# Kernel optimization log

Hardware: AMD Instinct MI355X
Metric: run time of the kernel (lower is better)

Reference implementation:

```python
"""Hybrid decoder block: parallel head groups (S5 diagonal state-space group + short gated convolution group)
sharing one combined input projection and one output projection, followed by a squared-ReLU MLP.
Every sub-layer uses sandwich RMSNorm (pre-norm on its input, post-norm on its output before the residual add).

Inputs:
  x: (BATCH, SEQ, D_MODEL) float32 residual stream
  per-layer parameters stacked on a leading DEPTH axis (see setup_inputs)
Output:
  (BATCH, SEQ, D_MODEL)
"""
import math
import jax, jax.numpy as jnp
from jax import lax

D_MODEL = 1024
BATCH = 8
SEQ = 8192
DEPTH = 1

D_MIX = D_MODEL
D_SSM = D_MIX // 2
D_CONV = D_MIX - D_SSM
SSM_GROUP = 16
N_SSM_GROUPS = D_SSM // SSM_GROUP
SSM_STATE = 64
CONV_WIDTH = 3
D_IN_PROJ = D_SSM + 3 * D_CONV
D_FF = 4 * D_MODEL
RMS_EPS = 1e-6
DT_MIN = 1e-3
DT_MAX = 1e-1


def rms_norm(x, g):
    xf = x.astype(jnp.float32)
    y = xf * lax.rsqrt(jnp.mean(xf * xf, axis=-1, keepdims=True) + RMS_EPS)
    return (y * g.astype(jnp.float32)).astype(x.dtype)


def _scan_combine(e1, e2):
    a1r, a1i, b1r, b1i = e1
    a2r, a2i, b2r, b2i = e2
    ar = a2r * a1r - a2i * a1i
    ai = a2r * a1i + a2i * a1r
    br = a2r * b1r - a2i * b1i + b2r
    bi = a2r * b1i + a2i * b1r + b2i
    return (ar, ai, br, bi)


def s5_group_mixer(u, lam_re, lam_im, log_dt, b_re, b_im, c_re, c_im, d_skip, w_glu):
    """u: (B, L, D_SSM). Each 16-channel group drives one 64-dim complex diagonal state (MIMO)."""
    bsz, seq, _ = u.shape
    uf = u.astype(jnp.float32).reshape(bsz, seq, N_SSM_GROUPS, SSM_GROUP)
    lr = lam_re.astype(jnp.float32)
    li = lam_im.astype(jnp.float32)
    dt = jnp.exp(log_dt.astype(jnp.float32))[:, None]
    mag = jnp.exp(lr * dt)
    abr = mag * jnp.cos(li * dt)
    abi = mag * jnp.sin(li * dt)
    nr, ni = abr - 1.0, abi
    den = lr * lr + li * li
    coef_r = (nr * lr + ni * li) / den
    coef_i = (ni * lr - nr * li) / den
    br_ = b_re.astype(jnp.float32)
    bi_ = b_im.astype(jnp.float32)
    bbar_r = coef_r[..., None] * br_ - coef_i[..., None] * bi_
    bbar_i = coef_r[..., None] * bi_ + coef_i[..., None] * br_
    bu_r = jnp.einsum('blgh,gph->blgp', uf, bbar_r)
    bu_i = jnp.einsum('blgh,gph->blgp', uf, bbar_i)
    a_r = jnp.broadcast_to(abr, bu_r.shape)
    a_i = jnp.broadcast_to(abi, bu_i.shape)
    _, _, xr, xi = lax.associative_scan(_scan_combine, (a_r, a_i, bu_r, bu_i), axis=1)
    y = (jnp.einsum('blgp,ghp->blgh', xr, c_re.astype(jnp.float32))
         - jnp.einsum('blgp,ghp->blgh', xi, c_im.astype(jnp.float32)))
    y = y + d_skip.astype(jnp.float32) * uf
    y = jax.nn.gelu(y.reshape(bsz, seq, D_SSM))
    y = y * jax.nn.sigmoid(y @ w_glu.astype(jnp.float32))
    return y.astype(u.dtype)


def short_conv_mixer(h, b_gate, c_gate, conv_w):
    """y = B * causal_depthwise_conv3(C * h); h, b_gate, c_gate: (B, L, D_CONV); conv_w: (3, D_CONV)."""
    z = c_gate * h
    zp = jnp.pad(z, ((0, 0), (CONV_WIDTH - 1, 0), (0, 0)))
    conv = (conv_w[0] * zp[:, :-2] + conv_w[1] * zp[:, 1:-1] + conv_w[2] * zp[:, 2:])
    return b_gate * conv


def setup_inputs(seed: int = 0) -> dict:
    key = jax.random.key(seed)
    ks = jax.random.split(key, 24)
    f32 = jnp.float32
    L = DEPTH
    x = jax.random.normal(ks[0], (BATCH, SEQ, D_MODEL), f32)

    def gain(k, n):
        return 1.0 + 0.01 * jax.random.normal(k, (L, n), f32)

    n_idx = jnp.arange(SSM_STATE, dtype=f32)
    lam_re = -0.5 + 0.01 * jax.random.normal(ks[1], (L, N_SSM_GROUPS, SSM_STATE), f32)
    lam_im = math.pi * n_idx + 0.01 * jax.random.normal(ks[2], (L, N_SSM_GROUPS, SSM_STATE), f32)
    log_dt = jax.random.uniform(ks[3], (L, N_SSM_GROUPS), f32, math.log(DT_MIN), math.log(DT_MAX))
    b_scale = (2.0 * SSM_GROUP) ** -0.5
    c_scale = (2.0 * SSM_STATE) ** -0.5
    return {
        "x": x,
        "g_pre_mix": gain(ks[4], D_MODEL),
        "w_in": jax.random.normal(ks[5], (L, D_MODEL, D_IN_PROJ), f32) * D_MODEL ** -0.5,
        "lam_re": lam_re,
        "lam_im": lam_im,
        "log_dt": log_dt,
        "b_re": jax.random.normal(ks[6], (L, N_SSM_GROUPS, SSM_STATE, SSM_GROUP), f32) * b_scale,
        "b_im": jax.random.normal(ks[7], (L, N_SSM_GROUPS, SSM_STATE, SSM_GROUP), f32) * b_scale,
        "c_re": jax.random.normal(ks[8], (L, N_SSM_GROUPS, SSM_GROUP, SSM_STATE), f32) * c_scale,
        "c_im": jax.random.normal(ks[9], (L, N_SSM_GROUPS, SSM_GROUP, SSM_STATE), f32) * c_scale,
        "d_skip": jax.random.normal(ks[10], (L, N_SSM_GROUPS, SSM_GROUP), f32),
        "w_glu": jax.random.normal(ks[11], (L, D_SSM, D_SSM), f32) * D_SSM ** -0.5,
        "conv_w": jax.random.normal(ks[12], (L, CONV_WIDTH, D_CONV), f32) * CONV_WIDTH ** -0.5,
        "g_ssm_out": gain(ks[13], D_SSM),
        "g_conv_out": gain(ks[14], D_CONV),
        "w_out": jax.random.normal(ks[15], (L, D_MIX, D_MODEL), f32) * D_MIX ** -0.5,
        "g_post_mix": gain(ks[16], D_MODEL),
        "g_pre_mlp": gain(ks[17], D_MODEL),
        "w_up": jax.random.normal(ks[18], (L, D_MODEL, D_FF), f32) * D_MODEL ** -0.5,
        "w_down": jax.random.normal(ks[19], (L, D_FF, D_MODEL), f32) * D_FF ** -0.5,
        "g_post_mlp": gain(ks[20], D_MODEL),
    }


def reference(x, g_pre_mix, w_in, lam_re, lam_im, log_dt, b_re, b_im, c_re, c_im, d_skip,
              w_glu, conv_w, g_ssm_out, g_conv_out, w_out, g_post_mix, g_pre_mlp, w_up,
              w_down, g_post_mlp):
    for i in range(DEPTH):
        hn = rms_norm(x, g_pre_mix[i])
        proj = hn @ w_in[i]
        u_ssm = proj[..., :D_SSM]
        h_conv = proj[..., D_SSM:D_SSM + D_CONV]
        b_gate = proj[..., D_SSM + D_CONV:D_SSM + 2 * D_CONV]
        c_gate = proj[..., D_SSM + 2 * D_CONV:]
        y_ssm = s5_group_mixer(u_ssm, lam_re[i], lam_im[i], log_dt[i], b_re[i], b_im[i],
                               c_re[i], c_im[i], d_skip[i], w_glu[i])
        y_conv = short_conv_mixer(h_conv, b_gate, c_gate, conv_w[i])
        y = jnp.concatenate([rms_norm(y_ssm, g_ssm_out[i]),
                             rms_norm(y_conv, g_conv_out[i])], axis=-1)
        x = x + rms_norm(y @ w_out[i], g_post_mix[i])
        hn = rms_norm(x, g_pre_mlp[i])
        m = jnp.square(jax.nn.relu(hn @ w_up[i])) @ w_down[i]
        x = x + rms_norm(m, g_post_mlp[i])
    return x
```

## Files before the change

### kernel.hip

```cpp
#define MK_MULTI 0
#include <hip/hip_runtime.h>
namespace pg8 {
#define PG8_LAS __attribute__((address_space(3)))
typedef unsigned short bf16_t;
typedef short bf16x8 __attribute__((ext_vector_type(8)));
typedef float f32x4 __attribute__((ext_vector_type(4)));
typedef unsigned u32x4 __attribute__((ext_vector_type(4)));
constexpr int BM = 256, BK = 64, HALF = 128, HTB = HALF * BK * 2  , STAGE_BYTES = 8 * HTB, NXCD = 8, WGM = 8;

__host__ __device__ __forceinline__ int lds_byte(int r, int c) { const int st = (r >> 4) * 2 + (c >> 5), rr = r & 15, cc = c & 31, ob = rr * 64 + cc * 2; return st * 1024 + (ob ^ (((ob >> 9) & 1) << 5)); }
__host__ __device__ __forceinline__ void stage_rc(int b, int& R, int& C) { const int st = b / 1024, sb = b % 1024, swz = sb ^ (((sb >> 9) & 1) << 5); R = (st >> 1) * 16 + swz / 64; C = (st & 1) * 32 + (swz % 64) / 2; }
__host__ __device__ __forceinline__ int perm32(int rho) { const int n = rho >> 4, i = rho & 15; return 8 * (i >> 2) + 4 * n + (i & 3); }

struct Unit { int pm, pn; };
struct Gemm { const bf16_t* A; const bf16_t* Bt; int M, N, K; };

struct StaticOrder {
    int nM, nN, nwg, G, c, nx, rev;
    __host__ __device__ void init(int M, int N, int G_, int c_, int nx_ = NXCD, int rev_ = 0) { nM = M / BM; nN = N / BM; nwg = nM * nN; G = G_; c = c_; nx = nx_; rev = (rev_ && nwg % G_ == 0) ? 1 : 0; }
    __host__ __device__ bool next(int i, Unit& u) const {
        const long L = (long)(rev ? (nwg / G - 1 - i) : i) * G + c; if (L >= nwg || L < 0) return false;
        int wgid = (int)L; { const int q = nwg / nx, r = nwg % nx, xcd = wgid % nx, off = wgid / nx; wgid = (xcd < r ? xcd * (q + 1) : r * (q + 1) + (xcd - r) * q) + off; }
        const int nig = WGM * nN, gid = wgid / nig, fm = gid * WGM, gsz = (nM - fm) < WGM ? (nM - fm) : WGM;
        u.pm = fm + ((wgid % nig) % gsz); u.pn = (wgid % nig) / gsz; return true;
// ... 403 lines not shown
                const double lrdt = lr * dt, lidt = li * dt;
                const double mag = exp(lrdt); double ang = lidt; ang -= 6.283185307179586476925 * rint(ang * 0.15915494309189533577);
                const double a1r = mag * cos(ang), a1i = mag * sin(ang);
                double pjr = 1.0, pji = 0.0, pqr = 1.0, pqi = 0.0;
                for (int k = 0; k < j; ++k) { const double t = pjr * a1r - pji * a1i; pji = pjr * a1i + pji * a1r; pjr = t; }
                for (int k = 0; k < 15 - j; ++k) { const double t = pqr * a1r - pqi * a1i; pqi = pqr * a1i + pqi * a1r; pqr = t; }
                const double p1r = pjr * a1r - pji * a1i, p1i = pjr * a1i + pji * a1r;
                shpow[(jj * 3 + 0) * 64 + p] = make_float2((float)pjr, (float)pji); shpow[(jj * 3 + 1) * 64 + p] = make_float2((float)pqr, (float)pqi); shpow[(jj * 3 + 2) * 64 + p] = make_float2((float)p1r, (float)p1i);
                if (jj == 0) {
                    const double nr = a1r - 1.0, ni = a1i, den = lr * lr + li * li;
                    shcoef[p] = make_float2((float)((nr * lr + ni * li) / den), (float)((ni * lr - nr * li) / den));
                    if (jq == 0) {
                        const double s16r = p1r * pqr - p1i * pqi, s16i = p1r * pqi + p1i * pqr;
                        double br = s16r, bi = s16i;
#pragma unroll
                        for (int k = 0; k < 6; ++k) { const double t = br * br - bi * bi; bi = 2.0 * br * bi; br = t; }
                        TSC[g * 64 + p] = make_float4((float)s16r, (float)s16i, (float)br, (float)bi);
                    }
                }
            }
            __syncthreads();
#pragma unroll
            for (int i = 0; i < 2; ++i) {
                const int e = tid + 512 * i;
                { const int p = e >> 4; const float2 co = shcoef[p]; const float br = b_re[g * 1024 + e], bi = b_im[g * 1024 + e]; shB[e] = make_float2(co.x * br - co.y * bi, co.x * bi + co.y * br); }
                shC[e] = make_float2(c_re[g * 1024 + e], c_im[g * 1024 + e]);
            }
            __syncthreads();
#pragma unroll
            for (int i = 0; i < 2; ++i) {
                const int e = tid + 512 * i, jj = e >> 8, hp = (e >> 4) & 15, h = e & 15, j = 4 * jq + jj; float val = 0.f;
#pragma unroll 8
                for (int p = 0; p < 64; ++p) {
                    const float2 A = shpow[(jj * 3 + 0) * 64 + p], bb = shB[p * 16 + h], cc = shC[hp * 64 + p];
                    const float tr = A.x * bb.x - A.y * bb.y, ti = A.x * bb.y + A.y * bb.x;
                    val += cc.x * tr - cc.y * ti;
                }
                if (j == 0 && hp == h) val += d_skip[g * 16 + hp];
                TKT[(size_t)g * KT_ELEMS + (h >> 3) * KT_PLANE + (1 + j) * 128 + hp * 8 + (h & 7)] = f2bf(val);
                if (jq == 0 && e < 256) TKT[(size_t)g * KT_ELEMS + (e >> 7) * KT_PLANE + (e & 127)] = 0;
            }
#pragma unroll 1
            for (int jj = 0; jj < 4; ++jj) {
                const int j = 4 * jq + jj;
#pragma unroll
                for (int i = 0; i < 4; ++i) {
                    const int e = tid + 512 * i;
                    {
                        const int h = e & 15, col = e >> 4, cidx = col >> 6, p = col & 63;
                        const float2 A = shpow[(jj * 3 + 1) * 64 + p], bb = shB[p * 16 + h];
                        const float tr = A.x * bb.x - A.y * bb.y, ti = A.x * bb.y + A.y * bb.x;
                        TWST[(size_t)g * 32768 + j * 2048 + (col >> 5) * 512 + (h >> 3) * 256 + (col & 31) * 8 + (h & 7)] = f2bf(cidx ? ti : tr);
                    }
                    {
                        const int hp = e & 15, p = (e >> 4) & 63, cidx = e >> 10;
                        const float2 A = shpow[(jj * 3 + 2) * 64 + p], cc = shC[hp * 64 + p];
                        const float tr = cc.x * A.x - cc.y * A.y, ti = cc.x * A.y + cc.y * A.x;
                        const int ni = j >> 1, n = (j & 1) * 16 + hp, kk = cidx * 4 + (p >> 4), k = p & 15;
                        TWOUT[(size_t)g * 32768 + (kk * 8 + ni) * 512 + (k >> 3) * 256 + n * 8 + (k & 7)] = f2bf(cidx ? -ti : tr);
                    }
                }
            }
            __syncthreads();
        }
    }
    {
        float* scr = (float*)(lds + wave * 8448);
        constexpr int I_IN = 16 * 64, I_GLU = 8 * 16, I_OUT = 16 * 32, I_UP = 16 * 128, I_DN = 64 * 32;
        constexpr int NITEMS = I_IN + I_GLU + I_OUT + I_UP + I_DN;
        for (int it = gw; it < NITEMS; it += NGW) {
            int r = it;
            if (r < I_IN) { transpose_item(a.in[2], 1024, 2048, (bf16_t*)(ws + WS_WIN), scr, r, lane, nullptr, true); continue; } r -= I_IN;
            if (r < I_GLU) { transpose_item(a.in[11], 512, 512, (bf16_t*)(ws + WS_WGLU), scr, r, lane); continue; } r -= I_GLU;
            if (r < I_OUT) { transpose_item(a.in[15], 1024, 1024, (bf16_t*)(ws + WS_WOUT), scr, r, lane); continue; } r -= I_OUT;
            if (r < I_UP) { transpose_item(a.in[18], 1024, 4096, (bf16_t*)(ws + WS_WUP), scr, r, lane, a.in[17]); continue; } r -= I_UP;
            transpose_item(a.in[19], 4096, 1024, (bf16_t*)(ws + WS_WDN), scr, r, lane);
        }
    }
}
__device__ __forceinline__ float pair_sum(float v) {
    v += __shfl_xor(v, 1); v += __shfl_xor(v, 2); v += __shfl_xor(v, 4); v += __shfl_xor(v, 16); v += __shfl_xor(v, 32); return v;
}
__device__ __forceinline__ void phase_xnorm(const Args& a, const Ctx& c) {
    const int tid = threadIdx.x, lane = tid & 63, wave = tid >> 6;
    const int gw = c.vb * 8 + wave, NGW = c.GV * 8;
    { float* SS = (float*)(a.ws + WS_SS) + (size_t)c.grp * M_HALF; for (int i = c.vb * 512 + tid; i < M_HALF; i += c.GV * 512) SS[i] = 0.f; }
    const float* x = a.in[0] + (size_t)c.m0 * DM; const float* gp = a.in[1]; bf16_t* HN = (bf16_t*)(c.wsg + G_HN); float* RINV = (float*)(a.ws + WS_RINV) + (size_t)c.grp * M_HALF;
    const int sub = (lane >> 3) & 1, cl = 32 * (lane >> 4) + 4 * (lane & 7);
    f32x4 gv[8];
#pragma unroll
    for (int j = 0; j < 8; ++j) gv[j] = *(const f32x4*)(gp + cl + 128 * j);
    f32x4 v[8], nx[8];
#pragma unroll
    for (int j = 0; j < 8; ++j) v[j] = __builtin_nontemporal_load((const f32x4*)(x + (size_t)(2 * gw + sub) * DM + cl + 128 * j));
    for (int pr = gw; pr < M_HALF / 2; pr += NGW) {
        const int pn = pr + NGW, r = 2 * pr;
        if (pn < M_HALF / 2) {
#pragma unroll
            for (int j = 0; j < 8; ++j) nx[j] = __builtin_nontemporal_load((const f32x4*)(x + (size_t)(2 * pn + sub) * DM + cl + 128 * j));
        }
        float ss = 0.f;
#pragma unroll
        for (int j = 0; j < 8; ++j) ss += (v[j].x * v[j].x + v[j].y * v[j].y) + (v[j].z * v[j].z + v[j].w * v[j].w);
        const float q = pair_sum(ss) * (1.f / DM) + RMS_EPS, rr = rsqrtf(q);
        if ((lane & 0x37) == 0) RINV[r + sub] = q * rr;
        bf16_t* hb = HN + (size_t)(r >> 4) * 16384 + (r & 15) * 32 + (lane >> 4) * 512 + (lane & 15) * 4;
#pragma unroll
        for (int j = 0; j < 8; ++j) {
            u32x2 o; o.x = cvt_pk_bf16(v[j].x * rr * gv[j].x, v[j].y * rr * gv[j].y); o.y = cvt_pk_bf16(v[j].z * rr * gv[j].z, v[j].w * rr * gv[j].w);
            *(u32x2*)(hb + j * 2048) = o;
        }
#pragma unroll
        for (int j = 0; j < 8; ++j) v[j] = nx[j];
    }
}

__device__ __forceinline__ f32x16 mfma32(bf16x8 a, bf16x8 b, f32x16 c) { return __builtin_amdgcn_mfma_f32_32x32x16_bf16(a, b, c, 0, 0, 0); }
__device__ __forceinline__ void phase_ssm(const Args& a, const Ctx& c, unsigned char* ldsg) {
    const int tid = threadIdx.x, lane = tid & 63, wave = __builtin_amdgcn_readfirstlane(tid >> 6);
    unsigned char* ws = a.ws;
    const bf16_t* lw = (const bf16_t*)ldsg;
    float2* shE = (float2*)(ldsg + 139776);
    const bf16_t* U3 = (const bf16_t*)(c.wsg + G_U3);
    bf16_t* YG = (bf16_t*)(c.wsg + G_YG);
    const float4* TSC = (const float4*)(ws + WS_TSC);
    const int boff = (lane >> 5) * 256 + (lane & 31) * 8;
    const int koff = (lane >> 5) * KT_PLANE + (lane & 31) * 8;
    for (int item = c.vb; item < 128; item += c.GV) {
        const int b = item >> 5, g = item & 31;
        {
            const u32x4* s0 = (const u32x4*)(ws + WS_TWST + (size_t)g * 65536); u32x4* d0 = (u32x4*)ldsg;
            const u32x4* s1 = (const u32x4*)(ws + WS_TWOUT + (size_t)g * 65536); u32x4* d1 = (u32x4*)(ldsg + 65536);
            const u32x4* s2 = (const u32x4*)(ws + WS_TKT + (size_t)g * (KT_ELEMS * 2)); u32x4* d2 = (u32x4*)(ldsg + 131072);
#pragma unroll
            for (int i = 0; i < 8; ++i) { d0[tid + 512 * i] = s0[tid + 512 * i]; d1[tid + 512 * i] = s1[tid + 512 * i]; }
            for (int i = tid; i < (KT_ELEMS * 2) / 16; i += 512) d2[i] = s2[i];
        }
        __syncthreads();
        const bf16_t* Ubg = U3 + (size_t)item * 131072;
        const bf16_t* Ul = Ubg + (lane & 31) * 256 + (lane >> 5) * 8;
        float* Sw = (float*)(c.wsg + G_SWS) + (size_t)item * 65536;
        bf16_t* Cw = (bf16_t*)(c.wsg + G_CWS) + (size_t)item * 65536;
        for (int q = 0; q < 2; ++q) {
            const int mb = wave * 2 + q;
            bf16x8 ua[16];
#pragma unroll
            for (int s = 0; s < 16; ++s) ua[s] = *(const bf16x8*)(Ul + mb * 8192 + s * 16);
#pragma unroll 1
            for (int nb = 0; nb < 4; ++nb) {
                f32x16 acc;
#pragma unroll
                for (int r = 0; r < 16; ++r) acc[r] = 0.f;
#pragma unroll
                for (int s = 0; s < 16; ++s) { const bf16x8 B = *(const bf16x8*)(lw + (s * 4 + nb) * 512 + boff); acc = mfma32(ua[s], B, acc); }
#pragma unroll
                for (int r = 0; r < 16; ++r) { const int row = (r & 3) + 8 * (r >> 2) + 4 * (lane >> 5); Sw[(size_t)(mb * 32 + row) * 128 + nb * 32 + (lane & 31)] = acc[r]; }
            }
        }
        __builtin_amdgcn_fence(__ATOMIC_RELEASE, "workgroup"); asm volatile("s_waitcnt vmcnt(0)" ::: "memory"); __builtin_amdgcn_fence(__ATOMIC_ACQUIRE, "workgroup");
        {
            const float4 sc = TSC[g * 64 + lane];
            const float* Sp = Sw + (size_t)(wave * 64) * 128 + lane;
            float sr[32], si[32];
            float xr = 0.f, xi = 0.f;
#pragma unroll 1
            for (int hb = 0; hb < 2; ++hb) {
#pragma unroll
                for (int n = 0; n < 32; ++n) { sr[n] = Sp[(hb * 32 + n) * 128]; si[n] = Sp[(hb * 32 + n) * 128 + 64]; }
#pragma unroll
                for (int n = 0; n < 32; ++n) { const float nr = sc.x * xr - sc.y * xi + sr[n], ni = sc.x * xi + sc.y * xr + si[n]; xr = nr; xi = ni; }
            }
            shE[wave * 64 + lane] = make_float2(xr, xi);
            __syncthreads();
            xr = 0.f; xi = 0.f;
            for (int v = 0; v < wave; ++v) { const float2 e = shE[v * 64 + lane]; const float nr = sc.z * xr - sc.w * xi + e.x, ni = sc.z * xi + sc.w * xr + e.y; xr = nr; xi = ni; }
            bf16_t* Cp = Cw + (size_t)(wave * 64) * 128 + lane;
#pragma unroll 1
            for (int hb = 0; hb < 2; ++hb) {
#pragma unroll
                for (int n = 0; n < 32; ++n) { sr[n] = Sp[(hb * 32 + n) * 128]; si[n] = Sp[(hb * 32 + n) * 128 + 64]; }
#pragma unroll
                for (int n = 0; n < 32; ++n) {
                    Cp[(hb * 32 + n) * 128] = f2bf(xr); Cp[(hb * 32 + n) * 128 + 64] = f2bf(xi);
                    const float nr = sc.x * xr - sc.y * xi + sr[n], ni = sc.x * xi + sc.y * xr + si[n]; xr = nr; xi = ni;
                }
            }
        }
        __builtin_amdgcn_fence(__ATOMIC_RELEASE, "workgroup"); asm volatile("s_waitcnt vmcnt(0)" ::: "memory"); __builtin_amdgcn_fence(__ATOMIC_ACQUIRE, "workgroup");
        for (int q = 0; q < 2; ++q) {
            const int mb = wave * 2 + q;
            bf16x8 ua[16], ca[8];
#pragma unroll
            for (int s = 0; s < 16; ++s) ua[s] = *(const bf16x8*)(Ul + mb * 8192 + s * 16);
#pragma unroll
            for (int kk = 0; kk < 8; ++kk) ca[kk] = *(const bf16x8*)(Cw + (size_t)(mb * 32 + (lane & 31)) * 128 + kk * 16 + (lane >> 5) * 8);
#pragma unroll 1
            for (int ni = 0; ni < 8; ++ni) {
                f32x16 acc;
#pragma unroll
                for (int r = 0; r < 16; ++r) acc[r] = 0.f;
#pragma unroll
                for (int s = 0; s < 16; ++s) if (s <= 2 * ni + 1) { const bf16x8 B = *(const bf16x8*)(lw + 65536 + (2 * ni - s + 1) * 128 + koff); acc = mfma32(ua[s], B, acc); }
#pragma unroll
                for (int kk = 0; kk < 8; ++kk) { const bf16x8 B = *(const bf16x8*)(lw + 32768 + (kk * 8 + ni) * 512 + boff); acc = mfma32(ca[kk], B, acc); }
                const int tau = 2 * ni + ((lane & 31) >> 4), hp = lane & 15;
#pragma unroll
                for (int r = 0; r < 16; ++r) {
                    const int row = (r & 3) + 8 * (r >> 2) + 4 * (lane >> 5);
                    const int tl = (mb * 32 + row) * 16 + tau;
                    YG[((size_t)(b * SEQ + tl)) * 512 + g * 16 + hp] = f2bf(gelu_tanh(acc[r]));
                }
            }
        }
        __syncthreads();
    }
}

__device__ __forceinline__ void unpack8(const u32x4 w, float (&f)[8]) { f[0] = bf_lo(w.x); f[1] = bf_hi(w.x); f[2] = bf_lo(w.y); f[3] = bf_hi(w.y); f[4] = bf_lo(w.z); f[5] = bf_hi(w.z); f[6] = bf_lo(w.w); f[7] = bf_hi(w.w); }
__device__ __forceinline__ u32x4 pack8(const float (&f)[8]) { u32x4 w; w.x = cvt_pk_bf16(f[0], f[1]); w.y = cvt_pk_bf16(f[2], f[3]); w.z = cvt_pk_bf16(f[4], f[5]); w.w = cvt_pk_bf16(f[6], f[7]); return w; }
__device__ __forceinline__ void phase_mix(const Args& a, const Ctx& c) {
    const int tid = threadIdx.x, lane = tid & 63, wave = tid >> 6;
    const int gw = c.vb * 8 + wave, NGW = c.GV * 8;
    const bf16_t* P = (const bf16_t*)(c.wsg + G_PROJ); bf16_t* YCAT = (bf16_t*)(c.wsg + G_YCAT); const float* SS = (const float*)(a.ws + WS_SS) + (size_t)c.grp * M_HALF;
    const float* cw = a.in[12]; const float* gc = a.in[14];
    const int j0 = 8 * lane;
    float w0[8], w1[8], w2[8], gcv[8];
#pragma unroll
    for (int j = 0; j < 8; ++j) { w0[j] = cw[j0 + j]; w1[j] = cw[512 + j0 + j]; w2[j] = cw[1024 + j0 + j]; gcv[j] = gc[j0 + j]; }
    constexpr int STRIP = 32;
    for (int st = gw; st < M_HALF / STRIP; st += NGW) {
        const int row0 = st * STRIP;
        float zp2[8], zp1[8];
        if ((row0 & (SEQ - 1)) == 0) {
#pragma unroll
            for (int j = 0; j < 8; ++j) { zp2[j] = 0.f; zp1[j] = 0.f; }
        } else {
            unpack8(*(const u32x4*)(P + (size_t)(row0 - 2) * 1024 + j0), zp2);
            unpack8(*(const u32x4*)(P + (size_t)(row0 - 1) * 1024 + j0), zp1);
        }
        constexpr int PR = 4;
        u32x4 lz[PR], lb[PR], nz[PR], nb[PR]; float ly[PR], ny[PR];
#pragma unroll
        for (int k = 0; k < PR; ++k) { const size_t r = (size_t)(row0 + k); lz[k] = *(const u32x4*)(P + r * 1024 + j0); lb[k] = *(const u32x4*)(P + r * 1024 + 512 + j0); ly[k] = SS[r]; }
        for (int i = 0; i < STRIP; i += PR) {
            if (i + PR < STRIP) {
#pragma unroll
                for (int k = 0; k < PR; ++k) { const size_t r = (size_t)(row0 + i + PR + k); nz[k] = *(const u32x4*)(P + r * 1024 + j0); nb[k] = *(const u32x4*)(P + r * 1024 + 512 + j0); ny[k] = SS[r]; }
            }
#pragma unroll
            for (int k = 0; k < PR; ++k) {
                const int row = row0 + i + k;
                float bg[8], z[8], yc[8];
                unpack8(lz[k], z); unpack8(lb[k], bg);
                float ssc = 0.f;
#pragma unroll
                for (int j = 0; j < 8; ++j) { yc[j] = bg[j] * (w0[j] * zp2[j] + w1[j] * zp1[j] + w2[j] * z[j]); ssc += yc[j] * yc[j]; }
                ssc = wave_sum(ssc);
                const float rc = rsqrtf(ssc * (1.f / 512.f) + RMS_EPS) * sqrtf(ly[k] * (1.f / 512.f) + RMS_EPS);
#pragma unroll
                for (int j = 0; j < 8; ++j) { yc[j] = yc[j] * rc * gcv[j]; zp2[j] = zp1[j]; zp1[j] = z[j]; }
                *(u32x4*)(YCAT + (size_t)row * 1024 + 512 + j0) = pack8(yc);
            }
#pragma unroll
            for (int k = 0; k < PR; ++k) { lz[k] = nz[k]; lb[k] = nb[k]; ly[k] = ny[k]; }
        }
    }
}

__device__ __forceinline__ void phase_resid6(const Args& a, const Ctx& c) {
    const int tid = threadIdx.x, lane = tid & 63, wave = tid >> 6;
    const int gw = c.vb * 8 + wave, NGW = c.GV * 8;
    const bf16_t* HN = (const bf16_t*)(c.wsg + G_HN); const float* RINV = (const float*)(a.ws + WS_RINV) + (size_t)c.grp * M_HALF;
    const bf16_t* O = (const bf16_t*)(c.wsg + G_O); bf16_t* X1B = (bf16_t*)(c.wsg + G_X1B);
    const float* SS = (const float*)(a.ws + WS_SS) + (size_t)c.grp * M_HALF;
    const int sub = (lane >> 3) & 1, cl = 32 * (lane >> 4) + 4 * (lane & 7), lo = (lane >> 4) * 512 + (lane & 15) * 4;
    f32x4 g1[8], gi[8];
#pragma unroll
    for (int j = 0; j < 8; ++j) { g1[j] = *(const f32x4*)(a.in[16] + cl + 128 * j); const f32x4 g0 = *(const f32x4*)(a.in[1] + cl + 128 * j); gi[j] = (f32x4){1.f / g0.x, 1.f / g0.y, 1.f / g0.z, 1.f / g0.w}; }
    u32x2 xv[8], nxv[8], ov[8], nov[8]; float ssv, nssv = 0.f, riv, nriv = 0.f;
    { const int r = 2 * gw; const size_t bo = (size_t)(r >> 4) * 16384 + (r & 15) * 32 + lo; ssv = SS[r + sub]; riv = RINV[r + sub];
#pragma unroll
      for (int j = 0; j < 8; ++j) { xv[j] = *(const u32x2*)(HN + bo + j * 2048); ov[j] = *(const u32x2*)(O + bo + j * 2048); } }
    for (int pr = gw; pr < M_HALF / 2; pr += NGW) {
        const int pn = pr + NGW, r = 2 * pr;
        if (pn < M_HALF / 2) { const int rn = 2 * pn; const size_t bo = (size_t)(rn >> 4) * 16384 + (rn & 15) * 32 + lo; nssv = SS[rn + sub]; nriv = RINV[rn + sub];
#pragma unroll
            for (int j = 0; j < 8; ++j) { nxv[j] = *(const u32x2*)(HN + bo + j * 2048); nov[j] = *(const u32x2*)(O + bo + j * 2048); } }
        f32x4 of[8]; float so = 0.f;
#pragma unroll
        for (int j = 0; j < 8; ++j) { of[j] = (f32x4){bf_lo(ov[j].x), bf_hi(ov[j].x), bf_lo(ov[j].y), bf_hi(ov[j].y)}; so += (of[j].x * of[j].x + of[j].y * of[j].y) + (of[j].z * of[j].z + of[j].w * of[j].w); }
        const float ro = rsqrtf(pair_sum(so) * (1.f / DM) + RMS_EPS * (ssv * (1.f / 512.f) + RMS_EPS));
        bf16_t* xb = X1B + (size_t)(r >> 4) * 16384 + (r & 15) * 32 + lo;
#pragma unroll
        for (int j = 0; j < 8; ++j) {
            const f32x4 xr = (f32x4){bf_lo(xv[j].x), bf_hi(xv[j].x), bf_lo(xv[j].y), bf_hi(xv[j].y)} * gi[j] * riv;
            const f32x4 x1 = xr + of[j] * ro * g1[j];
            u32x2 q; q.x = cvt_pk_bf16(x1.x, x1.y); q.y = cvt_pk_bf16(x1.z, x1.w); *(u32x2*)(xb + j * 2048) = q;
        }
#pragma unroll
        for (int j = 0; j < 8; ++j) { xv[j] = nxv[j]; ov[j] = nov[j]; }
        ssv = nssv; riv = nriv;
    }
}
__device__ __forceinline__ void phase_final(const Args& a, const Ctx& c) {
    const int tid = threadIdx.x, lane = tid & 63, wave = tid >> 6;
    const int gw = c.vb * 8 + wave, NGW = c.GV * 8;
    float* outp = a.out + (size_t)c.m0 * DM;
    const bf16_t* MO = (const bf16_t*)(c.wsg + G_HN); const bf16_t* X1B = (const bf16_t*)(c.wsg + G_X1B);
    const int sub = (lane >> 3) & 1, cl = 32 * (lane >> 4) + 4 * (lane & 7), lo = (lane >> 4) * 512 + (lane & 15) * 4;
    f32x4 g2[8];
#pragma unroll
    for (int j = 0; j < 8; ++j) g2[j] = *(const f32x4*)(a.in[20] + cl + 128 * j);
    u32x2 xv[8], nxv[8], mv[8], nmv[8];
    { const int r = 2 * gw; const size_t bo = (size_t)(r >> 4) * 16384 + (r & 15) * 32 + lo;
#pragma unroll
      for (int j = 0; j < 8; ++j) { xv[j] = *(const u32x2*)(X1B + bo + j * 2048); mv[j] = *(const u32x2*)(MO + bo + j * 2048); } }
    for (int pr = gw; pr < M_HALF / 2; pr += NGW) {
        const int pn = pr + NGW, r = 2 * pr;
        if (pn < M_HALF / 2) { const int rn = 2 * pn; const size_t bo = (size_t)(rn >> 4) * 16384 + (rn & 15) * 32 + lo;
#pragma unroll
            for (int j = 0; j < 8; ++j) { nxv[j] = *(const u32x2*)(X1B + bo + j * 2048); nmv[j] = *(const u32x2*)(MO + bo + j * 2048); } }
        f32x4 mf[8], x1[8]; float sm = 0.f, s1 = 0.f;
#pragma unroll
        for (int j = 0; j < 8; ++j) { mf[j] = (f32x4){bf_lo(mv[j].x), bf_hi(mv[j].x), bf_lo(mv[j].y), bf_hi(mv[j].y)};
            x1[j] = (f32x4){bf_lo(xv[j].x), bf_hi(xv[j].x), bf_lo(xv[j].y), bf_hi(xv[j].y)};
            sm += (mf[j].x * mf[j].x + mf[j].y * mf[j].y) + (mf[j].z * mf[j].z + mf[j].w * mf[j].w);
            s1 += (x1[j].x * x1[j].x + x1[j].y * x1[j].y) + (x1[j].z * x1[j].z + x1[j].w * x1[j].w); }
        sm = pair_sum(sm); s1 = pair_sum(s1);
        const float q1 = s1 * (1.f / DM) + RMS_EPS;
        const float rm = rsqrtf(sm * (1.f / DM) + RMS_EPS * q1 * q1);
        float* ob = outp + (size_t)(r + sub) * DM + cl;
#pragma unroll
        for (int j = 0; j < 8; ++j) __builtin_nontemporal_store(x1[j] + mf[j] * rm * g2[j], (f32x4*)(ob + 128 * j));
#pragma unroll
        for (int j = 0; j < 8; ++j) { xv[j] = nxv[j]; mv[j] = nmv[j]; }
    }
}

template <class Epi, bool ABLK = false> __device__ __forceinline__ void run_gemm(unsigned char* lds, const Ctx& c, const bf16_t* A, const bf16_t* Bt, int N, int K, const Epi& E, int rev = 0) {
    pg8::StaticOrder S; S.init(M_HALF, N, c.GV, c.vb, 4, rev);
    pg8::gemm_phase<Epi, pg8::StaticOrder, true, true, ABLK>((PG8_LAS unsigned char*)lds, pg8::Gemm{A, Bt, M_HALF, N, K}, S, E);
}
#ifdef PROBE_DUMMY
struct ProbeOrder : pg8::StaticOrder {
    int mode;
    __device__ bool next(int i, pg8::Unit& u) const { if (mode) { if (i >= 16) return false; u.pm = 0; u.pn = 0; return true; } return pg8::StaticOrder::next(i, u); }
};
#endif
__global__ void __launch_bounds__(512, 2) hymba_fwd(Args a) {
    extern __shared__ __attribute__((aligned(16))) unsigned char lds[];
    Ctx c;
    c.GV = (int)gridDim.x >> 1; c.grp = ((int)blockIdx.x & 7) >> 2; c.vb = (((int)blockIdx.x >> 3) << 2) | ((int)blockIdx.x & 3);
    c.m0 = c.grp * M_HALF; c.wsg = a.ws + WS_GROUP0 + (size_t)c.grp * GROUP_BYTES;
    unsigned char* ws = a.ws; unsigned char* wsg = c.wsg;
    volatile LAS unsigned* st = (volatile LAS unsigned*)((LAS unsigned char*)lds + LDS_ST_OFF);
    if (threadIdx.x < 4) st[threadIdx.x] = 0u;
    __syncthreads();
    const XcdBarrier gb = xcd_barrier_post((unsigned*)(ws + WS_BAR + (size_t)c.grp * BAR_STRIDE), st, (unsigned)c.GV);
    unsigned* wready = (unsigned*)(ws + WS_BAR + 2 * BAR_STRIDE);
    if (a.ph_lo < 0) cg::this_grid().sync();
    if (c.grp == 1) {
        phase_prep_w(a, c, lds);
#if defined(PROBE_X2) && (PROBE_X2 & 1)
        __syncthreads(); phase_prep_w(a, c, lds);
#endif
        asm volatile("s_waitcnt vmcnt(0)" ::: "memory");
        __syncthreads();
        if (threadIdx.x == 0) {
            __builtin_amdgcn_fence(__ATOMIC_RELEASE, "agent");
            asm volatile("s_waitcnt vmcnt(0)" ::: "memory");
            (void)__hip_atomic_fetch_add(wready, 1u, __ATOMIC_RELAXED, __HIP_MEMORY_SCOPE_AGENT);
        }
        phase_xnorm(a, c);
    } else {
        phase_xnorm(a, c);
        if (threadIdx.x == 0) {
            unsigned sp = 0;
            while (__hip_atomic_load(wready, __ATOMIC_RELAXED, __HIP_MEMORY_SCOPE_AGENT) < (unsigned)c.GV) { __builtin_amdgcn_s_sleep(2); if (++sp > (1u << 22)) break; }
            __builtin_amdgcn_fence(__ATOMIC_ACQUIRE, "agent");
            asm volatile("s_waitcnt vmcnt(0)" ::: "memory");
        }
        __syncthreads();
    }
    xcd_barrier(gb);
    run_gemm<EpiProj, true>(lds, c, (const bf16_t*)(wsg + G_HN), (const bf16_t*)(ws + WS_WIN), 2048, 1024, EpiProj{(bf16_t*)(wsg + G_U3), (bf16_t*)(wsg + G_PROJ)});
    xcd_barrier(gb);
    phase_ssm(a, c, lds);
    xcd_barrier(gb);
    run_gemm(lds, c, (const bf16_t*)(wsg + G_YG), (const bf16_t*)(ws + WS_WGLU), 512, 512, EpiGlu{(const bf16_t*)(wsg + G_YG), (bf16_t*)(wsg + G_YCAT), a.in[13], (float*)(ws + WS_SS) + (size_t)c.grp * M_HALF});
    xcd_barrier(gb);
    phase_mix(a, c);
#if defined(PROBE_X2) && (PROBE_X2 & 2)
    if (c.grp == 1) phase_mix(a, c);
#endif
    xcd_barrier(gb);
    run_gemm(lds, c, (const bf16_t*)(wsg + G_YCAT), (const bf16_t*)(ws + WS_WOUT), 1024, 1024, EpiStoreBlk<0>{(bf16_t*)(wsg + G_O), 1024});
    xcd_barrier(gb);
    phase_resid6(a, c);
#if defined(PROBE_X2) && (PROBE_X2 & 2)
    if (c.grp == 1) phase_resid6(a, c);
#endif
    xcd_barrier(gb);
#ifdef PROBE_DUMMY
#pragma unroll 1
    for (int rp = 0; rp < 2; ++rp) {
        ProbeOrder S; S.init(M_HALF, 4096, c.GV, c.vb, 4); S.mode = rp;
        EpiStore<1> E{rp ? (bf16_t*)(ws + WS_END) : (bf16_t*)(wsg + G_H), 4096};
        pg8::gemm_phase<EpiStore<1>, ProbeOrder, true, true>((PG8_LAS unsigned char*)lds, pg8::Gemm{(const bf16_t*)(wsg + G_X1B), (const bf16_t*)(ws + WS_WUP), M_HALF, 4096, 1024}, S, E);
        xcd_barrier(gb);
    }
#elif defined(PROBE_UP2)
#pragma unroll 1
    for (int rp = 0; rp < (c.grp == 1 ? 2 : 1); ++rp) {
        run_gemm(lds, c, (const bf16_t*)(wsg + G_X1B), (const bf16_t*)(ws + WS_WUP), 4096, 1024, EpiStore<1>{(bf16_t*)(wsg + G_H), 4096});
        xcd_barrier(gb);
    }
#else
    run_gemm<EpiStoreBlk<1>, true>(lds, c, (const bf16_t*)(wsg + G_X1B), (const bf16_t*)(ws + WS_WUP), 4096, 1024, EpiStoreBlk<1>{(bf16_t*)(wsg + G_H), 4096});
    xcd_barrier(gb);
#endif
    run_gemm<EpiStoreBlk<0>, true>(lds, c, (const bf16_t*)(wsg + G_H), (const bf16_t*)(ws + WS_WDN), 1024, 4096, EpiStoreBlk<0>{(bf16_t*)(wsg + G_HN), 1024}, 1);
    xcd_barrier(gb);
    phase_final(a, c);
#if defined(PROBE_X2) && (PROBE_X2 & 2)
    if (c.grp == 1) phase_final(a, c);
#endif
}

extern "C" void kernel_launch(void* const* d_in, const int* in_sizes, int n_in, void* d_out, int out_size, void* d_ws, size_t ws_size, hipStream_t stream) {
    static int grid = 0;
    if (grid == 0) {
        if (n_in != 21 || in_sizes[0] != M_TOK * DM || out_size != M_TOK * DM || ws_size < WS_END) {
            fprintf(stderr, "kernel_launch: unexpected shapes (n_in %d, in0 %d, out %d, ws %zu < %zu)\n", n_in, n_in > 0 ? in_sizes[0] : -1, out_size, ws_size, (size_t)WS_END); grid = -1; return; }
        int dev = 0, cus = 0, per_cu = 0;
        (void)hipGetDevice(&dev); (void)hipDeviceGetAttribute(&cus, hipDeviceAttributeMultiprocessorCount, dev);
        if (hipFuncSetAttribute((const void*)hymba_fwd, hipFuncAttributeMaxDynamicSharedMemorySize, LDS_BYTES) != hipSuccess) fprintf(stderr, "kernel_launch: hipFuncSetAttribute failed\n");
        if (hipOccupancyMaxActiveBlocksPerMultiprocessor(&per_cu, (const void*)hymba_fwd, 512, LDS_BYTES) != hipSuccess || per_cu < 1) { fprintf(stderr, "kernel_launch: occupancy query says %d\n", per_cu); per_cu = 1; }
        (void)hipGetLastError();
        grid = cus * per_cu;
        if (grid > 256) grid = 256;
        grid &= ~15;
        if (grid < 16) { fprintf(stderr, "kernel_launch: grid %d too small\n", grid); grid = -1; return; }
    }
    if (grid < 0) return;
    Args a{};
    for (int i = 0; i < 21; ++i) a.in[i] = (const float*)d_in[i];
    a.out = (float*)d_out; a.ws = (unsigned char*)d_ws;
    a.ph_lo = 0; a.ph_hi = N_PHASES;
    if (hipMemsetAsync((unsigned char*)d_ws + WS_BAR, 0, BAR_BYTES, stream) != hipSuccess) { fprintf(stderr, "kernel_launch: memset of the barrier words failed\n"); return; }
    void* args[] = {&a};
    hipError_t e = hipLaunchCooperativeKernel((const void*)hymba_fwd, dim3(grid), dim3(512), args, LDS_BYTES, stream);
    if (e != hipSuccess) fprintf(stderr, "kernel_launch: cooperative launch failed: %s (grid %d)\n", hipGetErrorString(e), grid);
}
```

Before: 1.574 ms.

## Let group 0 workgroups help finish group 1's final residual phase

```diff
diff --git a/kernel.hip b/kernel.hip
--- a/kernel.hip
+++ b/kernel.hip
@@ -729,11 +729,13 @@
         ssv = nssv; riv = nriv;
     }
 }
-__device__ __forceinline__ void phase_final(const Args& a, const Ctx& c) {
+__device__ __forceinline__ void phase_final(const Args& a, const Ctx& c, int tg, int p_lo, int p_hi) {
     const int tid = threadIdx.x, lane = tid & 63, wave = tid >> 6;
-    const int gw = c.vb * 8 + wave, NGW = c.GV * 8;
-    float* outp = a.out + (size_t)c.m0 * DM;
-    const bf16_t* MO = (const bf16_t*)(c.wsg + G_HN); const bf16_t* X1B = (const bf16_t*)(c.wsg + G_X1B);
+    const int gw = p_lo + c.vb * 8 + wave, NGW = c.GV * 8;
+    if (gw >= p_hi) return;
+    float* outp = a.out + (size_t)tg * M_HALF * DM;
+    const unsigned char* wst = a.ws + WS_GROUP0 + (size_t)tg * GROUP_BYTES;
+    const bf16_t* MO = (const bf16_t*)(wst + G_HN); const bf16_t* X1B = (const bf16_t*)(wst + G_X1B);
     const int sub = (lane >> 3) & 1, cl = 32 * (lane >> 4) + 4 * (lane & 7), lo = (lane >> 4) * 512 + (lane & 15) * 4;
     f32x4 g2[8];
 #pragma unroll
@@ -742,9 +744,9 @@
     { const int r = 2 * gw; const size_t bo = (size_t)(r >> 4) * 16384 + (r & 15) * 32 + lo;
 #pragma unroll
       for (int j = 0; j < 8; ++j) { xv[j] = *(const u32x2*)(X1B + bo + j * 2048); mv[j] = *(const u32x2*)(MO + bo + j * 2048); } }
-    for (int pr = gw; pr < M_HALF / 2; pr += NGW) {
+    for (int pr = gw; pr < p_hi; pr += NGW) {
         const int pn = pr + NGW, r = 2 * pr;
-        if (pn < M_HALF / 2) { const int rn = 2 * pn; const size_t bo = (size_t)(rn >> 4) * 16384 + (rn & 15) * 32 + lo;
+        if (pn < p_hi) { const int rn = 2 * pn; const size_t bo = (size_t)(rn >> 4) * 16384 + (rn & 15) * 32 + lo;
 #pragma unroll
             for (int j = 0; j < 8; ++j) { nxv[j] = *(const u32x2*)(X1B + bo + j * 2048); nmv[j] = *(const u32x2*)(MO + bo + j * 2048); } }
         f32x4 mf[8], x1[8]; float sm = 0.f, s1 = 0.f;
@@ -848,10 +850,24 @@
 #endif
     run_gemm<EpiStoreBlk<0>, true>(lds, c, (const bf16_t*)(wsg + G_H), (const bf16_t*)(ws + WS_WDN), 1024, 4096, EpiStoreBlk<0>{(bf16_t*)(wsg + G_HN), 1024}, 1);
     xcd_barrier(gb);
-    phase_final(a, c);
-#if defined(PROBE_X2) && (PROBE_X2 & 2)
-    if (c.grp == 1) phase_final(a, c);
-#endif
+    constexpr int NPAIR = M_HALF / 2, HELP = NPAIR / 8;
+    unsigned* ddone = wready + 128;
+    if (c.grp == 1 && threadIdx.x == 0) (void)__hip_atomic_fetch_add(ddone, 1u, __ATOMIC_RELAXED, __HIP_MEMORY_SCOPE_AGENT);
+#pragma unroll 1
+    for (int run = 0; run < (c.grp == 0 ? 2 : 1); ++run) {
+        if (run == 1) {
+            if (threadIdx.x == 0) {
+                unsigned sp = 0;
+                while (__hip_atomic_load(ddone, __ATOMIC_RELAXED, __HIP_MEMORY_SCOPE_AGENT) == 0u) { __builtin_amdgcn_s_sleep(2); if (++sp > (1u << 22)) break; }
+                __builtin_amdgcn_fence(__ATOMIC_ACQUIRE, "agent");
+                asm volatile("s_waitcnt vmcnt(0)" ::: "memory");
+            }
+            __syncthreads();
+        }
+        const int tg = run == 1 ? 1 : c.grp;
+        const int p_lo = run == 1 ? NPAIR - HELP : 0, p_hi = (c.grp == 1) ? NPAIR - HELP : NPAIR;
+        phase_final(a, c, tg, p_lo, p_hi);
+    }
 }
 
 extern "C" void kernel_launch(void* const* d_in, const int* in_sizes, int n_in, void* d_out, int out_size, void* d_ws, size_t ws_size, hipStream_t stream) {
```

Result: no change. 1.566 ms (-0.5%).
